# Performance work log

Measured on AMD Instinct MI355X. Metric: run time of the kernel, lower is better.

The kernel has to match this reference:

```python
"""Hybrid chunk-causal streaming encoder trunk, 4 layers with sandwich RMSNorm.

Even layers: one combined input projection feeds two parallel head groups:
  A = chunked softmax attention over a 9-chunk band (own chunk + 8 previous chunks)
      with a learned per-head bias indexed by clipped relative distance,
  B = stick-breaking attention (sigmoid stick-breaking weights, strictly causal, no PE).
  Head-group outputs are concatenated and mapped by one output projection.
Odd layers: Griffin / Hawk recurrent block (GeLU gate branch, causal width-4 depthwise conv,
  RG-LRU with block-diagonal gates, associative scan over time).
Every layer ends with a dense SwiGLU FFN. Every sub-layer: x = x + RMSNorm_post(f(RMSNorm_pre(x))).

Input x: (BATCH, SEQ, D_MODEL) float32. Output: (BATCH, SEQ, D_MODEL).
"""
import jax, jax.numpy as jnp
from jax import lax

D_MODEL = 1024
BATCH = 2
SEQ = 8192
DEPTH = 4

CHUNK = 64
N_LEFT_CHUNKS = 8
BAND = (N_LEFT_CHUNKS + 1) * CHUNK
HEAD_DIM = 64
N_HEADS_A = 8
N_HEADS_B = 8
A_W = N_HEADS_A * HEAD_DIM
B_W = N_HEADS_B * HEAD_DIM
MIX_W = A_W + B_W
REL_CLIP = 256
Q_BLOCK = 128
LRU_WIDTH = D_MODEL
LRU_BLOCKS = 4
LRU_BLOCK_W = LRU_WIDTH // LRU_BLOCKS
CONV_WIDTH = 4
LRU_C = 8.0
D_FF = -(-(8 * D_MODEL) // (3 * 256)) * 256
RMS_EPS = 1e-6
N_ATTN_LAYERS = (DEPTH + 1) // 2
N_REC_LAYERS = DEPTH // 2


def rmsnorm(x, g):
    xf = x.astype(jnp.float32)
    y = xf * lax.rsqrt(jnp.mean(xf * xf, axis=-1, keepdims=True) + RMS_EPS)
    return (y * g.astype(jnp.float32)).astype(x.dtype)


def chunked_relpos_attention(q, k, v, rel_bias):
    b, s, h, dh = q.shape
    nc = s // CHUNK
    qc = q.reshape(b, nc, CHUNK, h, dh)

    def gather_band(t):
        tc = t.reshape(b, nc, CHUNK, h, dh)
        tp = jnp.pad(tc, ((0, 0), (N_LEFT_CHUNKS, 0), (0, 0), (0, 0), (0, 0)))
        return jnp.concatenate([tp[:, j:j + nc] for j in range(N_LEFT_CHUNKS + 1)], axis=2)

    kb, vb = gather_band(k), gather_band(v)
    scores = jnp.einsum('bcqhd,bckhd->bhcqk', qc, kb).astype(jnp.float32) * (dh ** -0.5)
    qpos = N_LEFT_CHUNKS * CHUNK + jnp.arange(CHUNK)
    kpos = jnp.arange(BAND)
    rel = jnp.clip(qpos[:, None] - kpos[None, :], -REL_CLIP, REL_CLIP) + REL_CLIP
    bias = rel_bias[:, rel].astype(jnp.float32)
    key_chunk = jnp.arange(nc)[:, None] - N_LEFT_CHUNKS + (kpos // CHUNK)[None, :]
    valid = key_chunk >= 0
    scores = scores + bias[None, :, None, :, :]
    scores = jnp.where(valid[None, None, :, None, :], scores, -jnp.inf)
    p = jax.nn.softmax(scores, axis=-1).astype(v.dtype)
    o = jnp.einsum('bhcqk,bckhd->bcqhd', p, vb)
    return o.reshape(b, s, h * dh)


def stick_breaking_attention(q, k, v):
    b, s, h, dh = q.shape
    nb = s // Q_BLOCK
    scale = dh ** -0.5
    kpos = jnp.arange(s)
    q_blocks = q.reshape(b, nb, Q_BLOCK, h, dh).transpose(1, 0, 2, 3, 4)

    def one_block(args):
        q_blk, blk = args
        z = jnp.einsum('bqhd,bkhd->bhqk', q_blk, k).astype(jnp.float32) * scale
        qpos = blk * Q_BLOCK + jnp.arange(Q_BLOCK)
        causal = kpos[None, :] < qpos[:, None]
        log_beta = jax.nn.log_sigmoid(z)
        log_1m_beta = jnp.where(causal, jax.nn.log_sigmoid(-z), 0.0)
        after = lax.cumsum(log_1m_beta, axis=3, reverse=True) - log_1m_beta
        w = jnp.where(causal, jnp.exp(log_beta + after), 0.0).astype(v.dtype)
        return jnp.einsum('bhqk,bkhd->bqhd', w, v)

    o = lax.map(one_block, (q_blocks, jnp.arange(nb)))
    return o.transpose(1, 0, 2, 3, 4).reshape(b, s, h * dh)


def attention_mixer(h, w_in, rel_bias, w_out):
    b, s, _ = h.shape
    proj = h @ w_in
    part_a, part_b = proj[..., :3 * A_W], proj[..., 3 * A_W:]
    qa, ka, va = [t.reshape(b, s, N_HEADS_A, HEAD_DIM) for t in jnp.split(part_a, 3, axis=-1)]
    qs, ks, vs = [t.reshape(b, s, N_HEADS_B, HEAD_DIM) for t in jnp.split(part_b, 3, axis=-1)]
    out_a = chunked_relpos_attention(qa, ka, va, rel_bias)
    out_b = stick_breaking_attention(qs, ks, vs)
    return jnp.concatenate([out_a, out_b], axis=-1) @ w_out


def recurrent_mixer(h, w_in, conv_w, conv_b, w_a, b_a, w_i, b_i, lam, w_out):
    b, s, _ = h.shape
    proj = h @ w_in
    gate, xr = jnp.split(proj, 2, axis=-1)
    gate = jax.nn.gelu(gate, approximate=True)
    xc = lax.conv_general_dilated(
        xr, conv_w, window_strides=(1,), padding=[(CONV_WIDTH - 1, 0)],
        dimension_numbers=('NWC', 'WIO', 'NWC'), feature_group_count=LRU_WIDTH) + conv_b
    xg = xc.reshape(b, s, LRU_BLOCKS, LRU_BLOCK_W)
    r = jax.nn.sigmoid(jnp.einsum('bsni,nij->bsnj', xg, w_a) + b_a).reshape(b, s, LRU_WIDTH)
    i = jax.nn.sigmoid(jnp.einsum('bsni,nij->bsnj', xg, w_i) + b_i).reshape(b, s, LRU_WIDTH)
    log_a = -LRU_C * r.astype(jnp.float32) * jax.nn.softplus(-lam.astype(jnp.float32))
    a = jnp.exp(log_a)
    mult = jnp.sqrt(-jnp.expm1(2.0 * log_a))
    u = mult * (i * xc).astype(jnp.float32)

    def combine(left, right):
        a1, b1 = left
        a2, b2 = right
        return a1 * a2, a2 * b1 + b2

    _, hs = lax.associative_scan(combine, (a, u), axis=1)
    return (hs.astype(h.dtype) * gate) @ w_out


def swiglu(h, w_gate, w_up, w_down):
    return (jax.nn.silu(h @ w_gate) * (h @ w_up)) @ w_down


def setup_inputs(seed: int = 0) -> dict:
    key = jax.random.key(seed)
    ks = jax.random.split(key, 24)
    f32 = jnp.float32

    def nrm(k, shape, fan_in):
        return jax.random.normal(k, shape, f32) * (fan_in ** -0.5)

    def gain(k, shape):
        return 1.0 + 0.05 * jax.random.normal(k, shape, f32)

    u = jax.random.uniform(ks[12], (N_REC_LAYERS, LRU_WIDTH), f32, 0.9, 0.999)
    base = u ** (1.0 / LRU_C)
    lam = jnp.log(base) - jnp.log1p(-base)
    return {
        'x': jax.random.normal(ks[0], (BATCH, SEQ, D_MODEL), f32),
        'attn_w_in': nrm(ks[1], (N_ATTN_LAYERS, D_MODEL, 3 * MIX_W), D_MODEL),
        'attn_rel_bias': 0.2 * jax.random.normal(ks[2], (N_ATTN_LAYERS, N_HEADS_A, 2 * REL_CLIP + 1), f32),
        'attn_w_out': nrm(ks[3], (N_ATTN_LAYERS, MIX_W, D_MODEL), MIX_W),
        'rg_w_in': nrm(ks[4], (N_REC_LAYERS, D_MODEL, 2 * LRU_WIDTH), D_MODEL),
        'rg_conv_w': nrm(ks[5], (N_REC_LAYERS, CONV_WIDTH, 1, LRU_WIDTH), CONV_WIDTH),
        'rg_conv_b': 0.01 * jax.random.normal(ks[6], (N_REC_LAYERS, LRU_WIDTH), f32),
        'rg_w_a': nrm(ks[7], (N_REC_LAYERS, LRU_BLOCKS, LRU_BLOCK_W, LRU_BLOCK_W), LRU_BLOCK_W),
        'rg_b_a': 0.01 * jax.random.normal(ks[8], (N_REC_LAYERS, LRU_BLOCKS, LRU_BLOCK_W), f32),
        'rg_w_i': nrm(ks[9], (N_REC_LAYERS, LRU_BLOCKS, LRU_BLOCK_W, LRU_BLOCK_W), LRU_BLOCK_W),
        'rg_b_i': 0.01 * jax.random.normal(ks[10], (N_REC_LAYERS, LRU_BLOCKS, LRU_BLOCK_W), f32),
        'rg_lambda': lam,
        'rg_w_out': nrm(ks[11], (N_REC_LAYERS, LRU_WIDTH, D_MODEL), LRU_WIDTH),
        'norm_mix_pre': gain(ks[13], (DEPTH, D_MODEL)),
        'norm_mix_post': gain(ks[14], (DEPTH, D_MODEL)),
        'norm_ffn_pre': gain(ks[15], (DEPTH, D_MODEL)),
        'norm_ffn_post': gain(ks[16], (DEPTH, D_MODEL)),
        'ffn_w_gate': nrm(ks[17], (DEPTH, D_MODEL, D_FF), D_MODEL),
        'ffn_w_up': nrm(ks[18], (DEPTH, D_MODEL, D_FF), D_MODEL),
        'ffn_w_down': nrm(ks[19], (DEPTH, D_FF, D_MODEL), D_FF),
    }


def reference(x, attn_w_in, attn_rel_bias, attn_w_out, rg_w_in, rg_conv_w, rg_conv_b,
              rg_w_a, rg_b_a, rg_w_i, rg_b_i, rg_lambda, rg_w_out,
              norm_mix_pre, norm_mix_post, norm_ffn_pre, norm_ffn_post,
              ffn_w_gate, ffn_w_up, ffn_w_down):
    for layer in range(DEPTH):
        j = layer // 2
        h = rmsnorm(x, norm_mix_pre[layer])
        if layer % 2 == 0:
            m = attention_mixer(h, attn_w_in[j], attn_rel_bias[j], attn_w_out[j])
        else:
            m = recurrent_mixer(h, rg_w_in[j], rg_conv_w[j], rg_conv_b[j], rg_w_a[j], rg_b_a[j],
                                rg_w_i[j], rg_b_i[j], rg_lambda[j], rg_w_out[j])
        x = x + rmsnorm(m, norm_mix_post[layer])
        h = rmsnorm(x, norm_ffn_pre[layer])
        f = swiglu(h, ffn_w_gate[layer], ffn_w_up[layer], ffn_w_down[layer])
        x = x + rmsnorm(f, norm_ffn_post[layer])
    return x
```

## Files before the change

### kernel.hip

```cpp
#include <hip/hip_runtime.h>
#include <hip/hip_cooperative_groups.h>
#include <cstdio>
#include <cstdint>
namespace cg = cooperative_groups;

#define LAS __attribute__((address_space(3)))
typedef unsigned short bf16_t;
typedef short bf16x8 __attribute__((ext_vector_type(8)));
typedef float f32x4 __attribute__((ext_vector_type(4)));
typedef float f32x2 __attribute__((ext_vector_type(2)));
typedef float f32x16 __attribute__((ext_vector_type(16)));
typedef unsigned u32x4 __attribute__((ext_vector_type(4)));
typedef unsigned u32x2 __attribute__((ext_vector_type(2)));
typedef __bf16 bf16x2_t __attribute__((ext_vector_type(2)));

constexpr int BATCH = 2, SEQ = 8192, DM = 1024, DEPTH = 4, M = BATCH * SEQ;
constexpr int DFF = 2816, QKVW = 3072;
constexpr float RMS_EPS = 1e-6f;
constexpr float LOG2E = 1.4426950408889634f;

__device__ __forceinline__ unsigned cvtpk(float lo, float hi) { f32x2 v = {lo, hi}; bf16x2_t b = __builtin_convertvector(v, bf16x2_t); return __builtin_bit_cast(unsigned, b); }
__device__ __forceinline__ float bf_lo(unsigned w) { return __uint_as_float(w << 16); }
__device__ __forceinline__ float bf_hi(unsigned w) { return __uint_as_float(w & 0xffff0000u); }
__device__ __forceinline__ float fast_exp(float x) { return __builtin_amdgcn_exp2f(x * LOG2E); }
// ... 149 lines not shown
            PG8_LDB(B0, 0, 0); PG8_LDB(B1, 0, 1); PG8_SCHED; PG8_LDA(At, 0, 0); PG8_STAGE(PG8_SA(1, 1), Ab, a1 + hstepA, voffA);
            PG8_WAIT_V(8); PG8_WAIT_L(0); PG8_BAR; PG8_MMA(0, 0, At, B0); PG8_MMA(0, 1, At, B1); PG8_BAR; PG8_SCHED;
            PG8_LDA(At, 0, 1); PG8_STAGE(PG8_SB(0, 0), Bb, b2, voffB); PG8_STAGE(PG8_SB(0, 1), Bb, b2 + hstepB, voffB); PG8_STAGE(PG8_SA(0, 0), Ab, a2, voffA);
            PG8_WAIT_V(8); PG8_WAIT_L(0); PG8_BAR; PG8_MMA(1, 0, At, B0); PG8_MMA(1, 1, At, B1); PG8_BAR; PG8_SCHED;
            PG8_LDB(B0, 1, 0); PG8_LDB(B1, 1, 1); PG8_SCHED; PG8_LDA(At, 1, 0); PG8_STAGE(PG8_SA(0, 1), Ab, a2 + hstepA, voffA);
            PG8_WAIT_V(8); PG8_WAIT_L(0); PG8_BAR; PG8_MMA(0, 0, At, B0); PG8_MMA(0, 1, At, B1); PG8_BAR; PG8_SCHED;
            PG8_LDA(At, 1, 1); PG8_STAGE(PG8_SB(1, 0), Bb, b3, voffB); PG8_STAGE(PG8_SB(1, 1), Bb, b3 + hstepB, voffB); PG8_STAGE(PG8_SA(1, 0), Ab, a3, voffA);
            PG8_WAIT_V(8); PG8_WAIT_L(0); PG8_BAR; PG8_MMA(1, 0, At, B0); PG8_MMA(1, 1, At, B1); PG8_BAR; PG8_SCHED;
        }
        if constexpr (ALIGN_EPI) { if (wr == 0) PG8_BAR; }
        E(acc, cur, wr, wc, fr, fq);
        if (!has_next) break;
#pragma unroll
        for (int a = 0; a < 2; ++a)
#pragma unroll
            for (int b = 0; b < 2; ++b)
#pragma unroll
                for (int m = 0; m < 4; ++m)
#pragma unroll
                    for (int n = 0; n < 2; ++n) acc[a][b][m][n] = (f32x4){0.f, 0.f, 0.f, 0.f};
        cur = nxt; cA = nA; cB = nB; ++ui;
        if constexpr (ALIGN_EPI) { if (wr == 1) PG8_BAR; }
    }
    PG8_WAIT_V(0);
    if constexpr (!ALIGN_EPI) { if (wr == 0) PG8_BAR; }
    PG8_BAR;
#undef PG8_SA
#undef PG8_SB
#undef PG8_STAGE
#undef PG8_LDA
#undef PG8_LDB
#undef PG8_MMA
#undef PG8_WAIT_V
#undef PG8_WAIT_L
#undef PG8_BAR
#undef PG8_SCHED
#undef PG8_UA
#undef PG8_UB
}
}

namespace att {
typedef short v4i16_t __attribute__((ext_vector_type(4)));
constexpr int KPITCH = 144;
constexpr int KTILE = 64 * KPITCH;
constexpr int VTILE = 8192;
constexpr int OFF_K = 0, OFF_V = 2 * KTILE, OFF_BIAS = OFF_V + 2 * VTILE, OFF_FLAG = OFF_BIAS + 2064, LDS_BYTES = OFF_FLAG + 64;
constexpr float SB_CUT = -104.0f;
__device__ __forceinline__ int crow(int r, int hi) { return (r & 3) + 8 * (r >> 2) + 4 * hi; }
__device__ __forceinline__ v4i16_t vtr(LAS const unsigned char* p) { return __builtin_amdgcn_ds_read_tr16_b64_v4i16((LAS v4i16_t*)p); }

template <int MODE>
__device__ __forceinline__ void unit(const bf16_t* __restrict__ qkv, bf16_t* __restrict__ O, int b, int h, int qb, const float* __restrict__ relb, LAS unsigned char* lds) {
    const int tid = threadIdx.x, lane = tid & 63, l32 = lane & 31, hi = lane >> 5; const int w = __builtin_amdgcn_readfirstlane(tid >> 6);
    constexpr int QOFF = MODE == 0 ? 0 : 1536, KOFF = QOFF + 512, VOFF = QOFF + 1024, OOFF = MODE == 0 ? 0 : 512;
    const size_t rowbase = (size_t)b * SEQ;
    const int T0 = qb * 256 + w * 32;
    const int cw = 4 * qb + (w >> 1);
    bf16x8 qf[4];
    { const bf16_t* qp = qkv + (rowbase + T0 + l32) * QKVW + QOFF + h * 64 + hi * 8;
#pragma unroll
      for (int d0 = 0; d0 < 4; ++d0) qf[d0] = *(const bf16x8*)(qp + d0 * 16); }
    const int t_hi = 4 * qb + 3, t_lo = MODE == 0 ? (4 * qb - 8 > 0 ? 4 * qb - 8 : 0) : 0;
    const int n = t_hi - t_lo + 1;
    const bf16_t* Kg = qkv + rowbase * QKVW + KOFF + h * 64 + (size_t)(tid >> 3) * QKVW + (tid & 7) * 8;
    const bf16_t* Vg = qkv + rowbase * QKVW + VOFF + h * 64 + (size_t)(tid >> 3) * QKVW + (tid & 7) * 8;
    const int kst = (tid >> 3) * KPITCH + (tid & 7) * 16;
    const int vst = ((tid & 7) >> 2) * 4096 + (tid >> 3) * 64 + (tid & 3) * 16;
    LAS float* biasl = (LAS float*)(lds + OFF_BIAS);
    LAS int* flags = (LAS int*)(lds + OFF_FLAG);
    if (MODE == 0) { for (int i = tid; i < 513; i += 512) biasl[i] = relb[i] * LOG2E; }
#define TILE_OF(i) (MODE == 0 ? t_lo + (i) : t_hi - (i))
    u32x4 kreg, vreg;
    { const int t0 = TILE_OF(0); kreg = *(const u32x4*)(Kg + (size_t)t0 * 64 * QKVW); vreg = *(const u32x4*)(Vg + (size_t)t0 * 64 * QKVW); }
    *(LAS u32x4*)(lds + OFF_K + kst) = kreg; *(LAS u32x4*)(lds + OFF_V + vst) = vreg;
    __syncthreads();
    f32x16 o0 = {}, o1 = {};
    float mrun = -INFINITY, lsum = 0.f, carry = 0.f;
    bool alive = true;
    const int kfr = l32 * KPITCH + hi * 16;
    const int vfr = (4 * hi + ((lane & 15) >> 2)) * 64 + ((lane >> 4) & 1) * 32 + (lane & 3) * 8;
    const int tq = T0 + l32;
    for (int i = 0; i < n; ++i) {
        const int tile = TILE_OF(i); const int buf = i & 1;
        const bool more = (i + 1 < n);
        if (more) { const int t1 = TILE_OF(i + 1); kreg = *(const u32x4*)(Kg + (size_t)t1 * 64 * QKVW); vreg = *(const u32x4*)(Vg + (size_t)t1 * 64 * QKVW); }
        const bool act = MODE == 0 ? (tile >= cw - 8 && tile <= cw) : (tile <= cw && alive);
        if (act) {
            f32x16 p[2];
            LAS const unsigned char* kb_ = lds + OFF_K + buf * KTILE + kfr;
#pragma unroll
            for (int kb = 0; kb < 2; ++kb) { f32x16 a = {};
#pragma unroll
                for (int d0 = 0; d0 < 4; ++d0) { const bf16x8 kf = *(const LAS bf16x8*)(kb_ + kb * 32 * KPITCH + d0 * 32); a = __builtin_amdgcn_mfma_f32_32x32x16_bf16(kf, qf[d0], a, 0, 0, 0); }
                p[kb] = a; }
            const int tk0 = tile * 64 + 4 * hi;
            if (MODE == 0) {
                float rm = -INFINITY;
                const int rel0 = tq - tk0;
                const bool far = (T0 - tile * 64 - 63 >= 256);
                if (far) { const float bb = biasl[512];
#pragma unroll
                    for (int kb = 0; kb < 2; ++kb)
#pragma unroll
                        for (int r = 0; r < 16; ++r) { const float s = p[kb][r] * (0.125f * LOG2E) + bb; p[kb][r] = s; rm = fmaxf(rm, s); }
                } else {
#pragma unroll
                    for (int kb = 0; kb < 2; ++kb)
#pragma unroll
                        for (int r = 0; r < 16; ++r) { int rel = rel0 - 32 * kb - (r & 3) - 8 * (r >> 2); rel = rel > 256 ? 256 : rel;
                            const float s = p[kb][r] * (0.125f * LOG2E) + biasl[rel + 256]; p[kb][r] = s; rm = fmaxf(rm, s); }
                }
                rm = fmaxf(rm, __shfl_xor(rm, 32));
                const float mnew = fmaxf(mrun, rm); const float alpha = __builtin_amdgcn_exp2f(mrun - mnew); mrun = mnew;
                float ps = 0.f;
#pragma unroll
                for (int kb = 0; kb < 2; ++kb)
#pragma unroll
                    for (int r = 0; r < 16; ++r) { const float e = __builtin_amdgcn_exp2f(p[kb][r] - mnew); p[kb][r] = e; ps += e; }
                lsum = lsum * alpha + ps;
#pragma unroll
                for (int r = 0; r < 16; ++r) { o0[r] *= alpha; o1[r] *= alpha; }
            } else {
                const bool diag = (tile == cw);
                f32x16 l1v[2]; float G[8];
#pragma unroll
                for (int kb = 0; kb < 2; ++kb)
#pragma unroll
                    for (int g = 0; g < 4; ++g) { float gs = 0.f;
#pragma unroll
                        for (int e = 0; e < 4; ++e) { const int r = 4 * g + e; const float z = p[kb][r] * 0.125f;
                            const float sp = __builtin_amdgcn_logf(1.0f + __builtin_amdgcn_exp2f(-fabsf(z) * LOG2E)) * 0.6931471805599453f;
                            float lb = fminf(z, 0.f) - sp; float l1 = lb - z;
                            if (diag) { const int tk = tk0 + 32 * kb + 8 * g + e; if (tk >= tq) { l1 = 0.f; lb = -INFINITY; } }
                            p[kb][r] = lb; l1v[kb][r] = l1; gs += l1; }
                        G[4 * kb + g] = gs; }
                float Gp[8];
#pragma unroll
                for (int k = 0; k < 8; ++k) Gp[k] = __shfl_xor(G[k], 32);
                float R = 0.f; float suf[8];
#pragma unroll
                for (int k = 7; k >= 0; --k) { suf[k] = R + (hi == 0 ? Gp[k] : 0.f); R += G[k] + Gp[k]; }
#pragma unroll
                for (int kb = 0; kb < 2; ++kb)
#pragma unroll
                    for (int g = 0; g < 4; ++g) { float run = carry + suf[4 * kb + g];
#pragma unroll
                        for (int e = 3; e >= 0; --e) { const int r = 4 * g + e; const float wgt = __builtin_amdgcn_exp2f((p[kb][r] + run) * LOG2E); run += l1v[kb][r]; p[kb][r] = wgt; } }
                carry += R;
                alive = __builtin_amdgcn_ballot_w64(carry > SB_CUT) != 0ull;
            }
            bf16x8 pf[4];
#pragma unroll
            for (int ks = 0; ks < 4; ++ks) { const int kb = ks >> 1, r0 = 8 * (ks & 1);
                u32x4 t; t.x = cvtpk(p[kb][r0], p[kb][r0 + 1]); t.y = cvtpk(p[kb][r0 + 2], p[kb][r0 + 3]); t.z = cvtpk(p[kb][r0 + 4], p[kb][r0 + 5]); t.w = cvtpk(p[kb][r0 + 6], p[kb][r0 + 7]);
                pf[ks] = __builtin_bit_cast(bf16x8, t); }
            LAS const unsigned char* vb_ = lds + OFF_V + buf * VTILE + vfr;
#pragma unroll
            for (int ks = 0; ks < 4; ++ks) {
                { const v4i16_t lo = vtr(vb_ + ks * 1024), up = vtr(vb_ + ks * 1024 + 512);
                  const bf16x8 vf = {lo[0], lo[1], lo[2], lo[3], up[0], up[1], up[2], up[3]};
                  o0 = __builtin_amdgcn_mfma_f32_32x32x16_bf16(vf, pf[ks], o0, 0, 0, 0); }
                { const v4i16_t lo = vtr(vb_ + 4096 + ks * 1024), up = vtr(vb_ + 4096 + ks * 1024 + 512);
                  const bf16x8 vf = {lo[0], lo[1], lo[2], lo[3], up[0], up[1], up[2], up[3]};
                  o1 = __builtin_amdgcn_mfma_f32_32x32x16_bf16(vf, pf[ks], o1, 0, 0, 0); }
            }
        }
        if (more) { *(LAS u32x4*)(lds + OFF_K + (buf ^ 1) * KTILE + kst) = kreg; *(LAS u32x4*)(lds + OFF_V + (buf ^ 1) * VTILE + vst) = vreg; }
        if (MODE == 1) { if (lane == 0) flags[buf * 8 + w] = alive ? 1 : 0; }
        __syncthreads();
        if (MODE == 1) { int any = 0;
#pragma unroll
            for (int k = 0; k < 8; ++k) any |= flags[buf * 8 + k];
            if (!any) break; }
    }
    float inv = 1.0f;
    if (MODE == 0) { const float l = lsum + __shfl_xor(lsum, 32); inv = 1.0f / l; }
    bf16_t* op = O + (rowbase + T0 + l32) * DM + OOFF + h * 64 + 4 * hi;
#pragma unroll
    for (int g4 = 0; g4 < 4; ++g4) {
        u32x2 a, c; a.x = cvtpk(o0[4 * g4] * inv, o0[4 * g4 + 1] * inv); a.y = cvtpk(o0[4 * g4 + 2] * inv, o0[4 * g4 + 3] * inv);
        c.x = cvtpk(o1[4 * g4] * inv, o1[4 * g4 + 1] * inv); c.y = cvtpk(o1[4 * g4 + 2] * inv, o1[4 * g4 + 3] * inv);
        *(u32x2*)(op + 8 * g4) = a; *(u32x2*)(op + 32 + 8 * g4) = c; }
#undef TILE_OF
}
}

constexpr size_t MiB = 1u << 20;
constexpr size_t WS_NSP = 1 * MiB;
constexpr size_t WS_W_ATT_IN = 2 * MiB;
constexpr size_t WS_W_ATT_OUT = 14 * MiB;
constexpr size_t WS_W_RG_IN = 18 * MiB;
constexpr size_t WS_W_RG_OUT = 26 * MiB;
constexpr size_t WS_W_RG_GATES = 30 * MiB;
constexpr size_t WS_W_GU = 32 * MiB;
constexpr size_t WS_W_DOWN = 76 * MiB;
constexpr size_t WS_SUMP = 98 * MiB, WS_SUMH = 99 * MiB;
constexpr size_t WS_S0 = 100 * MiB, WS_S1 = 132 * MiB, WS_S2 = 164 * MiB, WS_S3 = 196 * MiB, WS_END = 228 * MiB;

struct Args {
    const float* x; const float* attn_w_in; const float* attn_rel_bias; const float* attn_w_out; const float* rg_w_in; const float* rg_conv_w; const float* rg_conv_b;
    const float* rg_w_a; const float* rg_b_a; const float* rg_w_i; const float* rg_b_i; const float* rg_lambda; const float* rg_w_out;
    const float* norm_mix_pre; const float* norm_mix_post; const float* norm_ffn_pre; const float* norm_ffn_post;
    const float* ffn_w_gate; const float* ffn_w_up; const float* ffn_w_down;
    float* out; unsigned char* ws;
};

#define XB_TMO      128
#define XB_XCNT(j)  (256  + 64 * (j))
#define XB_XSUB(j)  (1280 + 64 * (j))
#define XB_XGEN(j)  (2304 + 64 * (j))
#define XB_TOP      3328
#define XB_TOPGEN   3392
#define XCD_BAR_WORDS 3456
#define XB_SPIN_CAP (1u << 18)

__device__ __forceinline__ unsigned xb_ld(unsigned* p)              { return __hip_atomic_load(p, __ATOMIC_RELAXED, __HIP_MEMORY_SCOPE_AGENT); }
__device__ __forceinline__ unsigned xb_add(unsigned* p, unsigned v) { return __hip_atomic_fetch_add(p, v, __ATOMIC_RELAXED, __HIP_MEMORY_SCOPE_AGENT); }
__device__ __forceinline__ unsigned xb_xcc_id() { return (unsigned)__builtin_amdgcn_s_getreg((3 << 11) | 20) & 0xFu; }
#define XB_SPIN(cond, bar) do { unsigned _sp = 0; while (cond) { __builtin_amdgcn_s_sleep(1); \
    if ((++_sp & 255u) == 0u) { if (xb_ld(&(bar)[XB_TMO])) break; if (_sp > XB_SPIN_CAP) { atomicAdd(&(bar)[XB_TMO], 1u); break; } } } } while (0)

struct XcdBarrier {
    unsigned* bar; unsigned x;
    volatile LAS unsigned* st;
};

__device__ __forceinline__ XcdBarrier xcd_barrier_post(unsigned* bar, volatile LAS unsigned* st) {
    XcdBarrier b; b.bar = bar; b.x = xb_xcc_id(); b.st = st;
    if (threadIdx.x == 0) (void)xb_add(&bar[XB_XCNT(b.x)], 1u);
    return b;
}
__device__ __forceinline__ void xcd_barrier_complete(unsigned* bar, unsigned x, unsigned& nloc, unsigned& nx) {
    const unsigned G = gridDim.x * gridDim.y * gridDim.z;
    unsigned sum, cnt, mine, sp = 0u;
    for (;;) {
        sum = 0u; cnt = 0u; mine = 0u;
#pragma unroll
        for (unsigned j = 0; j < 16; ++j) { const unsigned c = xb_ld(&bar[XB_XCNT(j)]); sum += c; cnt += (c > 0u) ? 1u : 0u; mine = (j == x) ? c : mine; }
        if (sum == G) break;
        __builtin_amdgcn_s_sleep(1);
        if ((++sp & 255u) == 0u) { if (xb_ld(&bar[XB_TMO])) break; if (sp > XB_SPIN_CAP) { atomicAdd(&bar[XB_TMO], 1u); break; } }
    }
    nloc = mine > 0u ? mine : 1u; nx = cnt > 0u ? cnt : 1u;
}

__device__ __forceinline__ void xcd_barrier(const XcdBarrier& b) {
    asm volatile("s_waitcnt vmcnt(0)" ::: "memory");
    __syncthreads();
    if (threadIdx.x == 0) {
        unsigned* bar = b.bar;
        __builtin_amdgcn_s_waitcnt(0);
        unsigned nloc = b.st[0], nx = b.st[1];
        if (nloc == 0u) { xcd_barrier_complete(bar, b.x, nloc, nx); b.st[0] = nloc; b.st[1] = nx; }
        const unsigned old = xb_add(&bar[XB_XSUB(b.x)], 1u);
        const unsigned gen = old / nloc;
        if (old + 1u == (gen + 1u) * nloc) {
            __builtin_amdgcn_fence(__ATOMIC_RELEASE, "agent");
            asm volatile("s_waitcnt vmcnt(0)" ::: "memory");
            const unsigned og = xb_add(&bar[XB_TOP], 1u);
            const unsigned tg = og / nx;
            if (og + 1u == (tg + 1u) * nx) xb_add(&bar[XB_TOPGEN], 1u);
            else XB_SPIN(xb_ld(&bar[XB_TOPGEN]) == tg, bar);
            __builtin_amdgcn_fence(__ATOMIC_ACQUIRE, "agent");
            xb_add(&bar[XB_XGEN(b.x)], 1u);
            asm volatile("s_waitcnt vmcnt(0)" ::: "memory");
        } else {
            XB_SPIN(xb_ld(&bar[XB_XGEN(b.x)]) == gen, bar);
            __builtin_amdgcn_fence(__ATOMIC_ACQUIRE, "agent");
            asm volatile("s_waitcnt vmcnt(0)" ::: "memory");
        }
    }
    __syncthreads();
}


__device__ __forceinline__ unsigned long long karg_ld(int off) {
    auto kp = __builtin_amdgcn_kernarg_segment_ptr();
    unsigned long long r;
    asm volatile("s_load_dwordx2 %0, %1, %2\n\ts_waitcnt lgkmcnt(0)" : "=s"(r) : "s"(kp), "n"(off));
    return r;
}
#define KA(field) ((decltype(Args::field))karg_ld((int)__builtin_offsetof(Args, field)))
#define WSB(off) ((bf16_t*)(KA(ws) + (off)))
__device__ __forceinline__ float wave_sum(float v) {
#pragma unroll
    for (int o = 1; o < 64; o <<= 1) v += __shfl_xor(v, o);
    return v;
}
__device__ __forceinline__ void transpose_item(const float* __restrict__ W, int K, int N, bf16_t* __restrict__ WT, int base, bool inter, LAS float* scr, int item, int lane) {
    const int nblk = N / 32, kb = item / nblk, nb = item % nblk, k0 = 64 * kb, n0 = 32 * nb;
#pragma unroll 8
    for (int i = 0; i < 32; ++i) { const int kk = 2 * i + (lane >> 5); scr[kk * 33 + (lane & 31)] = W[(size_t)(k0 + kk) * N + n0 + (lane & 31)]; }
    asm volatile("s_waitcnt lgkmcnt(0)" ::: "memory");
    const int c = lane & 7;
    const int drow0 = base + (inter ? ((n0 >> 7) * 256 + (n0 & 127)) : n0);
#pragma unroll
    for (int j = 0; j < 4; ++j) { const int nn = (lane >> 3) + 8 * j; const LAS float* s = scr + (8 * c) * 33 + nn;
        u32x4 o; o.x = cvtpk(s[0 * 33], s[1 * 33]); o.y = cvtpk(s[2 * 33], s[3 * 33]); o.z = cvtpk(s[4 * 33], s[5 * 33]); o.w = cvtpk(s[6 * 33], s[7 * 33]);
        *(u32x4*)(WT + (size_t)(drow0 + nn) * K + k0 + 8 * c) = o; }
    asm volatile("s_waitcnt lgkmcnt(0)" ::: "memory");
}

__device__ __forceinline__ void rowpass(const float* xin, const bf16_t* mrow, const float* __restrict__ gpost, float* xout,
                                        const float* __restrict__ gpre, bf16_t* hout, int gw, int NGW, int lane) {
    f32x4 gp[4], gq[4];
#pragma unroll
    for (int j = 0; j < 4; ++j) { gp[j] = mrow ? ((const f32x4*)gpost)[lane + 64 * j] : (f32x4){0.f, 0.f, 0.f, 0.f}; gq[j] = gpre ? ((const f32x4*)gpre)[lane + 64 * j] : (f32x4){0.f, 0.f, 0.f, 0.f}; }
    for (int row = gw; row < M; row += NGW) {
        f32x4 v[4];
#pragma unroll
        for (int j = 0; j < 4; ++j) v[j] = ((const f32x4*)(xin + (size_t)row * DM))[lane + 64 * j];
        if (mrow) {
            f32x4 mv[4]; float s = 0.f;
#pragma unroll
            for (int j = 0; j < 4; ++j) { const u32x2 t = ((const u32x2*)(mrow + (size_t)row * DM))[lane + 64 * j]; mv[j] = (f32x4){bf_lo(t.x), bf_hi(t.x), bf_lo(t.y), bf_hi(t.y)};
                s += (mv[j].x * mv[j].x + mv[j].y * mv[j].y) + (mv[j].z * mv[j].z + mv[j].w * mv[j].w); }
            const float sc = 1.0f / sqrtf(wave_sum(s) * (1.0f / DM) + RMS_EPS);
#pragma unroll
            for (int j = 0; j < 4; ++j) v[j] = v[j] + mv[j] * sc * gp[j];
        }
        if (xout) {
#pragma unroll
            for (int j = 0; j < 4; ++j) ((f32x4*)(xout + (size_t)row * DM))[lane + 64 * j] = v[j];
        }
        if (gpre) {
            float s2 = 0.f;
#pragma unroll
            for (int j = 0; j < 4; ++j) s2 += (v[j].x * v[j].x + v[j].y * v[j].y) + (v[j].z * v[j].z + v[j].w * v[j].w);
            const float r = 1.0f / sqrtf(wave_sum(s2) * (1.0f / DM) + RMS_EPS);
#pragma unroll
            for (int j = 0; j < 4; ++j) { const f32x4 hv = v[j] * r * gq[j]; u32x2 t; t.x = cvtpk(hv.x, hv.y); t.y = cvtpk(hv.z, hv.w); ((u32x2*)(hout + (size_t)row * DM))[lane + 64 * j] = t; }
        }
    }
}

__device__ __forceinline__ void conv_phase(const bf16_t* __restrict__ xr, bf16_t* __restrict__ xc, const float* __restrict__ cw, const float* __restrict__ cbp, int gt, int nthr) {
    for (int it = gt; it < 1024 * 128; it += nthr) {
        const int cgp = it & 127, run = it >> 7, c0 = cgp * 8, r0 = run * 16;
        float cwt[4][8], cb[8];
#pragma unroll
        for (int t = 0; t < 4; ++t)
#pragma unroll
            for (int e = 0; e < 8; ++e) cwt[t][e] = cw[(size_t)t * DM + c0 + e];
#pragma unroll
        for (int e = 0; e < 8; ++e) cb[e] = cbp[c0 + e];
        float hst[3][8];
        const bool first = (r0 % SEQ) == 0;
#pragma unroll
        for (int t = 0; t < 3; ++t) { u32x4 q = {0u, 0u, 0u, 0u}; if (!first) q = *(const u32x4*)(xr + (size_t)(r0 - 3 + t) * DM + c0);
            hst[t][0] = bf_lo(q.x); hst[t][1] = bf_hi(q.x); hst[t][2] = bf_lo(q.y); hst[t][3] = bf_hi(q.y); hst[t][4] = bf_lo(q.z); hst[t][5] = bf_hi(q.z); hst[t][6] = bf_lo(q.w); hst[t][7] = bf_hi(q.w); }
#pragma unroll 4
        for (int r = 0; r < 16; ++r) {
            const u32x4 q = *(const u32x4*)(xr + (size_t)(r0 + r) * DM + c0);
            float cur[8] = {bf_lo(q.x), bf_hi(q.x), bf_lo(q.y), bf_hi(q.y), bf_lo(q.z), bf_hi(q.z), bf_lo(q.w), bf_hi(q.w)};
            float ov[8];
#pragma unroll
            for (int e = 0; e < 8; ++e) { ov[e] = cb[e] + cwt[0][e] * hst[0][e] + cwt[1][e] * hst[1][e] + cwt[2][e] * hst[2][e] + cwt[3][e] * cur[e];
                hst[0][e] = hst[1][e]; hst[1][e] = hst[2][e]; hst[2][e] = cur[e]; }
            u32x4 o; o.x = cvtpk(ov[0], ov[1]); o.y = cvtpk(ov[2], ov[3]); o.z = cvtpk(ov[4], ov[5]); o.w = cvtpk(ov[6], ov[7]);
            *(u32x4*)(xc + (size_t)(r0 + r) * DM + c0) = o;
        }
    }
}
__device__ __forceinline__ void scan1_phase(const bf16_t* __restrict__ LA, const bf16_t* __restrict__ U, float* __restrict__ sumP, float* __restrict__ sumH, int gt, int nthr) {
    for (int it = gt; it < 256 * 512; it += nthr) {
        const int cp = it & 511, ch = it >> 9; const size_t base = (size_t)ch * 64 * DM + cp * 2;
        float P0 = 1.f, P1 = 1.f, H0 = 0.f, H1 = 0.f;
#pragma unroll 8
        for (int r = 0; r < 64; ++r) { const unsigned la = *(const unsigned*)(LA + base + (size_t)r * DM), uu = *(const unsigned*)(U + base + (size_t)r * DM);
            const float a0 = fast_exp(bf_lo(la)), a1 = fast_exp(bf_hi(la));
            P0 *= a0; P1 *= a1; H0 = a0 * H0 + bf_lo(uu); H1 = a1 * H1 + bf_hi(uu); }
        *(f32x2*)(sumP + (size_t)ch * DM + cp * 2) = (f32x2){P0, P1}; *(f32x2*)(sumH + (size_t)ch * DM + cp * 2) = (f32x2){H0, H1};
    }
}
__device__ __forceinline__ void scan2_phase(const bf16_t* __restrict__ LA, const bf16_t* __restrict__ U, bf16_t* GT, const float* __restrict__ sumP, const float* __restrict__ sumH, int gt, int nthr) {
    for (int it = gt; it < 256 * 512; it += nthr) {
        const int cp = it & 511, ch = it >> 9, c = ch & 127, ch0 = ch - c; const size_t base = (size_t)ch * 64 * DM + cp * 2;
        float H0 = 0.f, H1 = 0.f;
#pragma unroll 8
        for (int k = 0; k < c; ++k) { const f32x2 p = *(const f32x2*)(sumP + (size_t)(ch0 + k) * DM + cp * 2), hh = *(const f32x2*)(sumH + (size_t)(ch0 + k) * DM + cp * 2);
            H0 = p.x * H0 + hh.x; H1 = p.y * H1 + hh.y; }
#pragma unroll 8
        for (int r = 0; r < 64; ++r) { const unsigned la = *(const unsigned*)(LA + base + (size_t)r * DM), uu = *(const unsigned*)(U + base + (size_t)r * DM), gg = *(const unsigned*)(GT + base + (size_t)r * DM);
            const float a0 = fast_exp(bf_lo(la)), a1 = fast_exp(bf_hi(la));
            H0 = a0 * H0 + bf_lo(uu); H1 = a1 * H1 + bf_hi(uu);
            *(unsigned*)(GT + base + (size_t)r * DM) = cvtpk(H0 * bf_lo(gg), H1 * bf_hi(gg)); }
    }
}

#ifndef PH
#define PH 0xffff
#endif
constexpr int NTHREADS = 512, NWAVES = 8;
constexpr int LDS_BYTES = 147456;

__global__ void __launch_bounds__(NTHREADS, 2) mega_fwd(Args a) {
    extern __shared__ __attribute__((aligned(16))) unsigned char lds_raw[];
    LAS unsigned char* lds = (LAS unsigned char*)lds_raw;
    cg::grid_group grid = cg::this_grid();
    const int tid = threadIdx.x, lane = tid & 63; const int wave = __builtin_amdgcn_readfirstlane(tid >> 6);
    const int G = gridDim.x, bx = blockIdx.x;
    const int vcu = (G % 8 == 0) ? (bx % 8) * (G / 8) + bx / 8 : bx;
    const int gw = vcu * NWAVES + wave, NGW = G * NWAVES;
    volatile LAS unsigned* bst = (volatile LAS unsigned*)(lds + 131072 + 64);
    if (tid < 2) bst[tid] = 0u;
    __syncthreads();
    const XcdBarrier xbar = xcd_barrier_post((unsigned*)KA(ws), bst);
#define S0 WSB(WS_S0)
#define S1 WSB(WS_S1)
#define S2 WSB(WS_S2)
#define S3 WSB(WS_S3)
#define WSP KA(ws)

    {
        LAS float* scr = (LAS float*)(lds + wave * 16384);
        unsigned char* const wsl = WSP;
        int off = 0;
        for (int job = 0; job < 36; ++job) {
            const float* W; int K, N, base = 0; bool inter = false; bf16_t* WT;
            if (job < 2) { W = KA(attn_w_in) + (size_t)job * DM * QKVW; K = DM; N = QKVW; WT = (bf16_t*)(wsl + WS_W_ATT_IN) + (size_t)job * QKVW * DM; }
            else if (job < 4) { const int j = job - 2; W = KA(attn_w_out) + (size_t)j * DM * DM; K = DM; N = DM; WT = (bf16_t*)(wsl + WS_W_ATT_OUT) + (size_t)j * DM * DM; }
            else if (job < 6) { const int j = job - 4; W = KA(rg_w_in) + (size_t)j * DM * 2048; K = DM; N = 2048; WT = (bf16_t*)(wsl + WS_W_RG_IN) + (size_t)j * 2048 * DM; }
            else if (job < 8) { const int j = job - 6; W = KA(rg_w_out) + (size_t)j * DM * DM; K = DM; N = DM; WT = (bf16_t*)(wsl + WS_W_RG_OUT) + (size_t)j * DM * DM; }
            else if (job < 24) { const int idx = job - 8, j = idx >> 3, which = (idx >> 2) & 1, blk = idx & 3;
                W = (which ? KA(rg_w_i) : KA(rg_w_a)) + (size_t)(j * 4 + blk) * 65536; K = 256; N = 256; WT = (bf16_t*)(wsl + WS_W_RG_GATES) + (size_t)j * 2048 * 256; base = blk * 512 + which * 128; inter = true; }
            else if (job < 28) { const int l = job - 24; W = KA(ffn_w_gate) + (size_t)l * DM * DFF; K = DM; N = DFF; WT = (bf16_t*)(wsl + WS_W_GU) + (size_t)l * 2 * DFF * DM; base = 0; inter = true; }
            else if (job < 32) { const int l = job - 28; W = KA(ffn_w_up) + (size_t)l * DM * DFF; K = DM; N = DFF; WT = (bf16_t*)(wsl + WS_W_GU) + (size_t)l * 2 * DFF * DM; base = 128; inter = true; }
            else { const int l = job - 32; W = KA(ffn_w_down) + (size_t)l * DFF * DM; K = DFF; N = DM; WT = (bf16_t*)(wsl + WS_W_DOWN) + (size_t)l * DM * DFF; }
            const int nitems = (K / 64) * (N / 32);
            int first = gw - off; first %= NGW; if (first < 0) first += NGW;
            for (int it = first; it < nitems; it += NGW) transpose_item(W, K, N, WT, base, inter, scr, it, lane);
            off = (off + nitems) % NGW;
        }
    }
    { float* cst = (float*)(WSP + WS_NSP); const int gt = vcu * NTHREADS + tid; if (gt < 2 * DM) { const int jj = gt >> 10, c = gt & 1023;
        cst[jj * 3072 + c] = KA(rg_b_a)[gt]; cst[jj * 3072 + 1024 + c] = KA(rg_b_i)[gt]; cst[jj * 3072 + 2048 + c] = -8.0f * log1pf(expf(-KA(rg_lambda)[gt])); } }
    grid.sync();

    for (int step = 0; step <= DEPTH * 10; ++step) {
        const int layer = step / 10, sub = step - layer * 10, j = layer >> 1; const bool is_attn = (layer & 1) == 0, fin = (step == DEPTH * 10);
        if (!fin && is_attn && (sub == 3 || sub == 4 || sub == 5)) continue;
        if (fin || sub == 0 || sub == 7) {
            const float* xin; const bf16_t* mrow; const float* gpost; float* xout; const float* gpre; bf16_t* hout = S0;
            if (fin) { xin = KA(out); mrow = S0; gpost = KA(norm_ffn_post) + (size_t)(DEPTH - 1) * DM; xout = KA(out); gpre = nullptr; hout = nullptr; }
            else if (sub == 0) {
                if (layer == 0) { xin = KA(x); mrow = nullptr; gpost = nullptr; xout = nullptr; }
                else { xin = KA(out); mrow = S0; gpost = KA(norm_ffn_post) + (size_t)(layer - 1) * DM; xout = KA(out); }
                gpre = KA(norm_mix_pre) + (size_t)layer * DM;
            } else { xin = (layer == 0) ? KA(x) : KA(out); mrow = is_attn ? S1 : S2; gpost = KA(norm_mix_post) + (size_t)layer * DM; xout = KA(out); gpre = KA(norm_ffn_pre) + (size_t)layer * DM; }
            rowpass(xin, mrow, gpost, xout, gpre, hout, gw, NGW, lane);
        } else if (sub == 1 || sub == 3 || sub == 6 || sub == 8 || sub == 9) {
            unsigned oA, oB, oP0, oP1 = 0; int N, K = DM, lda = DM, ldb = DM, ash = 0, ael = 0, mode = pg8::EPI_STORE, ldc = DM;
            if (sub == 1) { oA = WS_S0; if (is_attn) { oB = WS_W_ATT_IN + j * (QKVW * DM * 2); N = QKVW; oP0 = WS_S1; ldc = QKVW; }
                            else { oB = WS_W_RG_IN + j * (2048 * DM * 2); N = 2048; mode = pg8::EPI_RECIN; oP0 = WS_S1; oP1 = WS_S2; } }
            else if (sub == 3) { oA = WS_S3; oB = WS_W_RG_GATES + j * (2048 * 256 * 2); N = 2048; K = 256; ldb = 256; ash = 1; ael = 256; mode = pg8::EPI_GATES; oP0 = 0; oP1 = WS_NSP + j * (3072 * 4); }
            else if (sub == 6) { N = DM; if (is_attn) { oA = WS_S0; oB = WS_W_ATT_OUT + j * (DM * DM * 2); oP0 = WS_S1; } else { oA = WS_S1; oB = WS_W_RG_OUT + j * (DM * DM * 2); oP0 = WS_S2; } }
            else if (sub == 8) { oA = WS_S0; oB = WS_W_GU + layer * (2 * DFF * DM * 2); N = 2 * DFF; mode = pg8::EPI_SWIGLU; oP0 = WS_S1; ldc = DFF; }
            else { oA = WS_S1; oB = WS_W_DOWN + layer * (DM * DFF * 2); N = DM; K = DFF; lda = DFF; ldb = DFF; oP0 = WS_S0; }
            unsigned char* const wsl = WSP;
            pg8::Gemm g{(const bf16_t*)(wsl + oA), (const bf16_t*)(wsl + oB), K, lda, ldb, ash, ael}; pg8::StaticOrder S; S.init(M, N, G, bx);
            pg8::Epi E{mode, wsl + oP0, wsl + oP1, ldc};
            pg8::gemm_phase<true>(lds, g, S, E);
        } else if (sub == 2) {
            if (is_attn) {
                for (int uu = vcu; uu < 1024; uu += G) {
                    const int uidx = uu & 511;
                    const int qb = uidx & 31, hh = (uidx >> 5) & 7, bb = uidx >> 8;
                    if (uu < 512) att::unit<0>(S1, S0, bb, hh, qb, KA(attn_rel_bias) + (size_t)(j * 8 + hh) * 513, lds);
                    else att::unit<1>(S1, S0, bb, hh, qb, nullptr, lds);
                }
            } else conv_phase(S2, S3, KA(rg_conv_w) + (size_t)j * 4 * DM, KA(rg_conv_b) + (size_t)j * DM, vcu * NTHREADS + tid, G * NTHREADS);
        } else if (sub == 4) scan1_phase(S2, S0, (float*)(WSP + WS_SUMP), (float*)(WSP + WS_SUMH), vcu * NTHREADS + tid, G * NTHREADS);
        else scan2_phase(S2, S0, S1, (const float*)(WSP + WS_SUMP), (const float*)(WSP + WS_SUMH), vcu * NTHREADS + tid, G * NTHREADS);
        if (!fin) xcd_barrier(xbar);
    }
}

#undef WSP
#undef S0
#undef S1
#undef S2
#undef S3
extern "C" void kernel_launch(void* const* d_in, const int* in_sizes, int n_in, void* d_out, int out_size, void* d_ws, size_t ws_size, hipStream_t stream) {
    static int grid = 0;
    if (grid == 0) {
        if (n_in != 20 || in_sizes[0] != M * DM || out_size != M * DM || ws_size < WS_END) { fprintf(stderr, "kernel_launch: unexpected shapes (n_in %d, in0 %d, out %d, ws %zu); nothing launched\n", n_in, n_in > 0 ? in_sizes[0] : -1, out_size, ws_size); grid = -1; return; }
        int dev = 0, cus = 0, per_cu = 0;
        if (hipGetDevice(&dev) != hipSuccess || hipDeviceGetAttribute(&cus, hipDeviceAttributeMultiprocessorCount, dev) != hipSuccess) { grid = -1; return; }
        if (hipFuncSetAttribute((const void*)mega_fwd, hipFuncAttributeMaxDynamicSharedMemorySize, LDS_BYTES) != hipSuccess) { fprintf(stderr, "kernel_launch: hipFuncSetAttribute failed\n"); grid = -1; return; }
        if (hipOccupancyMaxActiveBlocksPerMultiprocessor(&per_cu, (const void*)mega_fwd, NTHREADS, LDS_BYTES) != hipSuccess || per_cu < 1) { fprintf(stderr, "kernel_launch: occupancy query says %d\n", per_cu); per_cu = 1; }
        (void)hipGetLastError();
        grid = cus * 1;
    }
    if (grid < 0) return;
    if (hipMemsetAsync(d_ws, 0, 16384, stream) != hipSuccess) { fprintf(stderr, "kernel_launch: memset of the barrier words failed\n"); return; }
    Args a{};
    a.x = (const float*)d_in[0]; a.attn_w_in = (const float*)d_in[1]; a.attn_rel_bias = (const float*)d_in[2]; a.attn_w_out = (const float*)d_in[3];
    a.rg_w_in = (const float*)d_in[4]; a.rg_conv_w = (const float*)d_in[5]; a.rg_conv_b = (const float*)d_in[6]; a.rg_w_a = (const float*)d_in[7]; a.rg_b_a = (const float*)d_in[8];
    a.rg_w_i = (const float*)d_in[9]; a.rg_b_i = (const float*)d_in[10]; a.rg_lambda = (const float*)d_in[11]; a.rg_w_out = (const float*)d_in[12];
    a.norm_mix_pre = (const float*)d_in[13]; a.norm_mix_post = (const float*)d_in[14]; a.norm_ffn_pre = (const float*)d_in[15]; a.norm_ffn_post = (const float*)d_in[16];
    a.ffn_w_gate = (const float*)d_in[17]; a.ffn_w_up = (const float*)d_in[18]; a.ffn_w_down = (const float*)d_in[19];
    a.out = (float*)d_out; a.ws = (unsigned char*)d_ws;
    void* args[] = {&a};
    hipError_t e = hipLaunchCooperativeKernel((const void*)mega_fwd, dim3(grid), dim3(NTHREADS), args, LDS_BYTES, stream);
    if (e != hipSuccess) fprintf(stderr, "kernel_launch: cooperative launch failed: %s (grid %d)\n", hipGetErrorString(e), grid);
}
```

Before: 2.328 ms.

## Store residual stream in bf16, unroll rowpass over two rows, fold first norm into prologue

Between sub-layers the residual stream is now stored in bf16 instead of fp32 (in the output buffer, and in a workspace slot for the last layer). Only the final pass writes fp32 output. rowpass now handles two rows per iteration, issuing all loads before the reductions to expose more memory-level parallelism. The layer-0 pre-norm pass is moved into the weight-conversion prologue so one grid barrier step is skipped. The intent is to cut the memory traffic and barrier cost of these bandwidth-bound passes, at the cost of extra rounding error in the residual accumulation. Optional PROBE repetition switches are added but are off by default.

```diff
diff --git a/kernel.hip b/kernel.hip
--- a/kernel.hip
+++ b/kernel.hip
@@ -475,35 +475,53 @@
     asm volatile("s_waitcnt lgkmcnt(0)" ::: "memory");
 }
 
-__device__ __forceinline__ void rowpass(const float* xin, const bf16_t* mrow, const float* __restrict__ gpost, float* xout,
+__device__ __forceinline__ void rowpass(const void* xin, bool xin_bf, const bf16_t* mrow, const float* __restrict__ gpost, void* xout, bool xout_bf,
                                         const float* __restrict__ gpre, bf16_t* hout, int gw, int NGW, int lane) {
     f32x4 gp[4], gq[4];
 #pragma unroll
     for (int j = 0; j < 4; ++j) { gp[j] = mrow ? ((const f32x4*)gpost)[lane + 64 * j] : (f32x4){0.f, 0.f, 0.f, 0.f}; gq[j] = gpre ? ((const f32x4*)gpre)[lane + 64 * j] : (f32x4){0.f, 0.f, 0.f, 0.f}; }
-    for (int row = gw; row < M; row += NGW) {
-        f32x4 v[4];
-#pragma unroll
-        for (int j = 0; j < 4; ++j) v[j] = ((const f32x4*)(xin + (size_t)row * DM))[lane + 64 * j];
-        if (mrow) {
-            f32x4 mv[4]; float s = 0.f;
-#pragma unroll
-            for (int j = 0; j < 4; ++j) { const u32x2 t = ((const u32x2*)(mrow + (size_t)row * DM))[lane + 64 * j]; mv[j] = (f32x4){bf_lo(t.x), bf_hi(t.x), bf_lo(t.y), bf_hi(t.y)};
-                s += (mv[j].x * mv[j].x + mv[j].y * mv[j].y) + (mv[j].z * mv[j].z + mv[j].w * mv[j].w); }
-            const float sc = 1.0f / sqrtf(wave_sum(s) * (1.0f / DM) + RMS_EPS);
-#pragma unroll
-            for (int j = 0; j < 4; ++j) v[j] = v[j] + mv[j] * sc * gp[j];
-        }
-        if (xout) {
-#pragma unroll
-            for (int j = 0; j < 4; ++j) ((f32x4*)(xout + (size_t)row * DM))[lane + 64 * j] = v[j];
-        }
-        if (gpre) {
-            float s2 = 0.f;
-#pragma unroll
-            for (int j = 0; j < 4; ++j) s2 += (v[j].x * v[j].x + v[j].y * v[j].y) + (v[j].z * v[j].z + v[j].w * v[j].w);
-            const float r = 1.0f / sqrtf(wave_sum(s2) * (1.0f / DM) + RMS_EPS);
-#pragma unroll
-            for (int j = 0; j < 4; ++j) { const f32x4 hv = v[j] * r * gq[j]; u32x2 t; t.x = cvtpk(hv.x, hv.y); t.y = cvtpk(hv.z, hv.w); ((u32x2*)(hout + (size_t)row * DM))[lane + 64 * j] = t; }
+    for (int row0 = gw; row0 < M; row0 += 2 * NGW) {
+        f32x4 v[2][4], mv[2][4];
+#pragma unroll
+        for (int k = 0; k < 2; ++k) { const size_t row = (size_t)row0 + (size_t)k * NGW;
+            if (xin_bf) {
+#pragma unroll
+                for (int j = 0; j < 4; ++j) { const u32x2 t = ((const u32x2*)((const bf16_t*)xin + row * DM))[lane + 64 * j]; v[k][j] = (f32x4){bf_lo(t.x), bf_hi(t.x), bf_lo(t.y), bf_hi(t.y)}; }
+            } else {
+#pragma unroll
+                for (int j = 0; j < 4; ++j) v[k][j] = ((const f32x4*)((const float*)xin + row * DM))[lane + 64 * j];
+            }
+            if (mrow) {
+#pragma unroll
+                for (int j = 0; j < 4; ++j) { const u32x2 t = ((const u32x2*)(mrow + row * DM))[lane + 64 * j]; mv[k][j] = (f32x4){bf_lo(t.x), bf_hi(t.x), bf_lo(t.y), bf_hi(t.y)}; }
+            } }
+#pragma unroll
+        for (int k = 0; k < 2; ++k) { const size_t row = (size_t)row0 + (size_t)k * NGW;
+            if (mrow) { float s = 0.f;
+#pragma unroll
+                for (int j = 0; j < 4; ++j) s += (mv[k][j].x * mv[k][j].x + mv[k][j].y * mv[k][j].y) + (mv[k][j].z * mv[k][j].z + mv[k][j].w * mv[k][j].w);
+                const float sc = 1.0f / sqrtf(wave_sum(s) * (1.0f / DM) + RMS_EPS);
+#pragma unroll
+                for (int j = 0; j < 4; ++j) v[k][j] = v[k][j] + mv[k][j] * sc * gp[j];
+            }
+            if (xout) {
+                if (xout_bf) {
+#pragma unroll
+                    for (int j = 0; j < 4; ++j) { u32x2 t; t.x = cvtpk(v[k][j].x, v[k][j].y); t.y = cvtpk(v[k][j].z, v[k][j].w); ((u32x2*)((bf16_t*)xout + row * DM))[lane + 64 * j] = t;
+                        v[k][j] = (f32x4){bf_lo(t.x), bf_hi(t.x), bf_lo(t.y), bf_hi(t.y)}; }
+                } else {
+#pragma unroll
+                    for (int j = 0; j < 4; ++j) ((f32x4*)((float*)xout + row * DM))[lane + 64 * j] = v[k][j];
+                }
+            }
+            if (gpre) {
+                float s2 = 0.f;
+#pragma unroll
+                for (int j = 0; j < 4; ++j) s2 += (v[k][j].x * v[k][j].x + v[k][j].y * v[k][j].y) + (v[k][j].z * v[k][j].z + v[k][j].w * v[k][j].w);
+                const float r = 1.0f / sqrtf(wave_sum(s2) * (1.0f / DM) + RMS_EPS);
+#pragma unroll
+                for (int j = 0; j < 4; ++j) { const f32x4 hv = v[k][j] * r * gq[j]; u32x2 t; t.x = cvtpk(hv.x, hv.y); t.y = cvtpk(hv.z, hv.w); ((u32x2*)(hout + row * DM))[lane + 64 * j] = t; }
+            }
         }
     }
 }
@@ -562,8 +580,8 @@
     }
 }
 
-#ifndef PH
-#define PH 0xffff
+#ifndef PROBE
+#define PROBE 0
 #endif
 constexpr int NTHREADS = 512, NWAVES = 8;
 constexpr int LDS_BYTES = 147456;
@@ -590,6 +608,7 @@
         LAS float* scr = (LAS float*)(lds + wave * 16384);
         unsigned char* const wsl = WSP;
         int off = 0;
+        for (int rep = 0; rep < ((PROBE & 4) ? 2 : 1); ++rep)
         for (int job = 0; job < 36; ++job) {
             const float* W; int K, N, base = 0; bool inter = false; bf16_t* WT;
             if (job < 2) { W = KA(attn_w_in) + (size_t)job * DM * QKVW; K = DM; N = QKVW; WT = (bf16_t*)(wsl + WS_W_ATT_IN) + (size_t)job * QKVW * DM; }
@@ -609,20 +628,21 @@
     }
     { float* cst = (float*)(WSP + WS_NSP); const int gt = vcu * NTHREADS + tid; if (gt < 2 * DM) { const int jj = gt >> 10, c = gt & 1023;
         cst[jj * 3072 + c] = KA(rg_b_a)[gt]; cst[jj * 3072 + 1024 + c] = KA(rg_b_i)[gt]; cst[jj * 3072 + 2048 + c] = -8.0f * log1pf(expf(-KA(rg_lambda)[gt])); } }
+    rowpass(KA(x), false, nullptr, nullptr, nullptr, false, KA(norm_mix_pre), S0, gw, NGW, lane);
     grid.sync();
 
     for (int step = 0; step <= DEPTH * 10; ++step) {
         const int layer = step / 10, sub = step - layer * 10, j = layer >> 1; const bool is_attn = (layer & 1) == 0, fin = (step == DEPTH * 10);
         if (!fin && is_attn && (sub == 3 || sub == 4 || sub == 5)) continue;
+        if (step == 0) continue;
         if (fin || sub == 0 || sub == 7) {
-            const float* xin; const bf16_t* mrow; const float* gpost; float* xout; const float* gpre; bf16_t* hout = S0;
-            if (fin) { xin = KA(out); mrow = S0; gpost = KA(norm_ffn_post) + (size_t)(DEPTH - 1) * DM; xout = KA(out); gpre = nullptr; hout = nullptr; }
-            else if (sub == 0) {
-                if (layer == 0) { xin = KA(x); mrow = nullptr; gpost = nullptr; xout = nullptr; }
-                else { xin = KA(out); mrow = S0; gpost = KA(norm_ffn_post) + (size_t)(layer - 1) * DM; xout = KA(out); }
-                gpre = KA(norm_mix_pre) + (size_t)layer * DM;
-            } else { xin = (layer == 0) ? KA(x) : KA(out); mrow = is_attn ? S1 : S2; gpost = KA(norm_mix_post) + (size_t)layer * DM; xout = KA(out); gpre = KA(norm_ffn_pre) + (size_t)layer * DM; }
-            rowpass(xin, mrow, gpost, xout, gpre, hout, gw, NGW, lane);
+            const void* xin; bool xin_bf = true; const bf16_t* mrow; const float* gpost; void* xout; bool xout_bf = true; const float* gpre; bf16_t* hout = S0;
+            bf16_t* const XL = (bf16_t*)(WSP + WS_W_GU);
+            if (fin) { xin = XL; mrow = S0; gpost = KA(norm_ffn_post) + (size_t)(DEPTH - 1) * DM; xout = KA(out); xout_bf = false; gpre = nullptr; hout = nullptr; }
+            else if (sub == 0) { xin = KA(out); mrow = S0; gpost = KA(norm_ffn_post) + (size_t)(layer - 1) * DM; xout = KA(out); gpre = KA(norm_mix_pre) + (size_t)layer * DM; }
+            else { if (layer == 0) { xin = KA(x); xin_bf = false; } else xin = KA(out);
+                   mrow = is_attn ? S1 : S2; gpost = KA(norm_mix_post) + (size_t)layer * DM; xout = (layer == DEPTH - 1) ? (void*)XL : (void*)KA(out); gpre = KA(norm_ffn_pre) + (size_t)layer * DM; }
+            rowpass(xin, xin_bf, mrow, gpost, xout, xout_bf, gpre, hout, gw, NGW, lane);
         } else if (sub == 1 || sub == 3 || sub == 6 || sub == 8 || sub == 9) {
             unsigned oA, oB, oP0, oP1 = 0; int N, K = DM, lda = DM, ldb = DM, ash = 0, ael = 0, mode = pg8::EPI_STORE, ldc = DM;
             if (sub == 1) { oA = WS_S0; if (is_attn) { oB = WS_W_ATT_IN + j * (QKVW * DM * 2); N = QKVW; oP0 = WS_S1; ldc = QKVW; }
@@ -634,9 +654,10 @@
             unsigned char* const wsl = WSP;
             pg8::Gemm g{(const bf16_t*)(wsl + oA), (const bf16_t*)(wsl + oB), K, lda, ldb, ash, ael}; pg8::StaticOrder S; S.init(M, N, G, bx);
             pg8::Epi E{mode, wsl + oP0, wsl + oP1, ldc};
-            pg8::gemm_phase<true>(lds, g, S, E);
+            for (int rep = 0; rep < ((PROBE & 1) ? 2 : 1); ++rep) pg8::gemm_phase<true>(lds, g, S, E);
         } else if (sub == 2) {
             if (is_attn) {
+                for (int rep = 0; rep < ((PROBE & 2) ? 2 : 1); ++rep)
                 for (int uu = vcu; uu < 1024; uu += G) {
                     const int uidx = uu & 511;
                     const int qb = uidx & 31, hh = (uidx >> 5) & 7, bb = uidx >> 8;
@@ -646,7 +667,7 @@
             } else conv_phase(S2, S3, KA(rg_conv_w) + (size_t)j * 4 * DM, KA(rg_conv_b) + (size_t)j * DM, vcu * NTHREADS + tid, G * NTHREADS);
         } else if (sub == 4) scan1_phase(S2, S0, (float*)(WSP + WS_SUMP), (float*)(WSP + WS_SUMH), vcu * NTHREADS + tid, G * NTHREADS);
         else scan2_phase(S2, S0, S1, (const float*)(WSP + WS_SUMP), (const float*)(WSP + WS_SUMH), vcu * NTHREADS + tid, G * NTHREADS);
-        if (!fin) xcd_barrier(xbar);
+        if (!fin) { xcd_barrier(xbar); if (PROBE & 8) xcd_barrier(xbar); }
     }
 }
 
```

After: 2.271 ms. -2.4%, faster.
